# Performance work log

Measured on AMD Instinct MI355X. Metric: run time of the kernel, lower is better.

The kernel has to match this reference:

```python
"""Hybrid streaming-encoder trunk: 4 interleaved residual layers.

Layer i uses token mixer (i mod 2):
  0 -> chunked spatial-gating MLP (gMLP SGU, 128-position causal blocks, 16 channel groups)
  1 -> RWKV-7 time mixing (token shift, data-dependent decay, generalized delta-rule state)
Every layer is followed by a gated ConvFFN channel mixer (causal depthwise conv, width 3).
Pre-RMSNorm before every sub-layer, plain residual adds, one final RMSNorm.

Input  x: (BATCH, SEQ, D_MODEL) float32
Output  : (BATCH, SEQ, D_MODEL)
"""
import jax, jax.numpy as jnp
from jax import lax

D_MODEL = 1024
BATCH = 8
SEQ = 4096
DEPTH = 4

CHUNK = 64
N_MIXERS = 2
N_A_LAYERS = (DEPTH + 1) // 2
N_B_LAYERS = DEPTH // 2

SGU_CHUNK = 2 * CHUNK
SGU_HALF = D_MODEL
SGU_GROUPS = 16
SGU_GROUP_DIM = SGU_HALF // SGU_GROUPS

RWKV_HEAD_DIM = 64
RWKV_HEADS = D_MODEL // RWKV_HEAD_DIM
DECAY_LORA = 64
AAA_LORA = 64
GATE_LORA = 160
GN_EPS = 64e-5
N_SHIFT_MIX = 6

FFN_DIM = 2816
CONV_WIDTH = 3
RMS_EPS = 1e-6


def rms_norm(x, g):
    xf = x.astype(jnp.float32)
    y = xf * lax.rsqrt(jnp.mean(xf * xf, axis=-1, keepdims=True) + RMS_EPS)
    return (y * g.astype(jnp.float32)).astype(x.dtype)


def sgu_mixer(h, w_in, b_in, g_v, w_s, b_s, w_out):
    """gMLP spatial gating: out = (u * (W_s v + b)) W_out, W_s lower-triangular per 128-block."""
    B, S, _ = h.shape
    z = jax.nn.gelu(h @ w_in + b_in, approximate=False)
    u, v = jnp.split(z, 2, axis=-1)
    v = rms_norm(v, g_v)
    n_blk = S // SGU_CHUNK
    v = v.reshape(B, n_blk, SGU_CHUNK, SGU_GROUPS, SGU_GROUP_DIM)
    causal = jnp.tril(jnp.ones((SGU_CHUNK, SGU_CHUNK), dtype=bool))
    w_causal = jnp.where(causal[None], w_s, 0)
    v = jnp.einsum('gts,bnsgc->bntgc', w_causal, v) + b_s.T[None, None, :, :, None]
    y = u * v.reshape(B, S, SGU_HALF)
    return y @ w_out


def token_shift(x):
    return jnp.pad(x, ((0, 0), (1, 0), (0, 0)))[:, :-1]


def wkv7_scan(r, w, k, v, a, b):
    """S_t = S_{t-1} diag(w_t) + (S_{t-1} a_t) b_t^T + v_t k_t^T ; y_t = S_t r_t.
    All inputs (B,S,H,N) float32; state (B,H,N_v,N_k)."""
    B, S, H, N = r.shape

    def step(state, inp):
        r_t, w_t, k_t, v_t, a_t, b_t = inp
        sa = jnp.einsum('bhvk,bhk->bhv', state, a_t)
        state = (state * w_t[:, :, None, :]
                 + sa[..., None] * b_t[:, :, None, :]
                 + v_t[..., None] * k_t[:, :, None, :])
        y_t = jnp.einsum('bhvk,bhk->bhv', state, r_t)
        return state, y_t

    xs = tuple(jnp.swapaxes(t, 0, 1) for t in (r, w, k, v, a, b))
    s0 = jnp.zeros((B, H, N, N), jnp.float32)
    _, ys = lax.scan(step, s0, xs)
    return jnp.swapaxes(ys, 0, 1)


def rwkv7_mixer(h, mu, w_r, w_k, w_v, w_o, w0, w1, w2, a0, a1, a2,
                g1, g2, k_k, k_a, r_k, ln_w, ln_b):
    B, S, D = h.shape
    H, N = RWKV_HEADS, RWKV_HEAD_DIM
    f32 = jnp.float32
    xx = token_shift(h) - h
    xr = h + xx * mu[0]
    xw = h + xx * mu[1]
    xk = h + xx * mu[2]
    xv = h + xx * mu[3]
    xa = h + xx * mu[4]
    xg = h + xx * mu[5]
    r = xr @ w_r
    k = xk @ w_k
    v = xv @ w_v
    w = -jax.nn.softplus(-(w0 + jnp.tanh(xw @ w1) @ w2)) - 0.5
    a = jax.nn.sigmoid(a0 + (xa @ a1) @ a2)
    g = jax.nn.sigmoid(xg @ g1) @ g2

    def heads(t):
        return t.reshape(B, S, H, N).astype(f32)

    kk = heads(k * k_k)
    kk = kk * lax.rsqrt(jnp.maximum(jnp.sum(kk * kk, -1, keepdims=True), 1e-24))
    k = k * (1 + (a - 1) * k_a)
    r_h, k_h, v_h, a_h = heads(r), heads(k), heads(v), heads(a)
    decay = jnp.exp(-jnp.exp(heads(w)))
    y = wkv7_scan(r_h, decay, k_h, v_h, -kk, kk * a_h)
    mean = jnp.mean(y, -1, keepdims=True)
    var = jnp.mean(jnp.square(y - mean), -1, keepdims=True)
    y = ((y - mean) * lax.rsqrt(var + GN_EPS)).reshape(B, S, D)
    y = y * ln_w.astype(f32) + ln_b.astype(f32)
    bonus = jnp.sum(r_h * k_h * r_k.astype(f32), -1, keepdims=True) * v_h
    y = (y + bonus.reshape(B, S, D)).astype(h.dtype)
    return (y * g) @ w_o


def conv_ffn(h, w_up, conv_w, conv_b, w_down):
    """Gated MLP with causal depthwise conv (width 3) between up-projection and activation."""
    S = h.shape[1]
    z = h @ w_up
    zp = jnp.pad(z, ((0, 0), (CONV_WIDTH - 1, 0), (0, 0)))
    z = sum(zp[:, j:j + S] * conv_w[j] for j in range(CONV_WIDTH)) + conv_b
    gate, val = jnp.split(z, 2, axis=-1)
    return (jax.nn.silu(gate) * val) @ w_down


def setup_inputs(seed: int = 0) -> dict:
    key = jax.random.key(seed)
    ks = iter(jax.random.split(key, 40))
    f32 = jnp.float32

    def nrm(shape, scale):
        return jax.random.normal(next(ks), shape, f32) * scale

    def gain(shape):
        return 1.0 + 0.05 * jax.random.normal(next(ks), shape, f32)

    D, NA, NB = D_MODEL, N_A_LAYERS, N_B_LAYERS
    H2, F2 = 2 * SGU_HALF, 2 * FFN_DIM
    return {
        "x": nrm((BATCH, SEQ, D), 1.0),
        "norm_mix_g": gain((DEPTH, D)),
        "norm_ffn_g": gain((DEPTH, D)),
        "norm_final_g": gain((D,)),
        "sgu_w_in": nrm((NA, D, H2), D ** -0.5),
        "sgu_b_in": nrm((NA, H2), 0.02),
        "sgu_g_v": gain((NA, SGU_HALF)),
        "sgu_w_s": nrm((NA, SGU_GROUPS, SGU_CHUNK, SGU_CHUNK), 0.5 * SGU_CHUNK ** -0.5),
        "sgu_b_s": gain((NA, SGU_GROUPS, SGU_CHUNK)),
        "sgu_w_out": nrm((NA, SGU_HALF, D), SGU_HALF ** -0.5),
        "rwkv_mu": jax.random.uniform(next(ks), (NB, N_SHIFT_MIX, D), f32),
        "rwkv_w_r": nrm((NB, D, D), D ** -0.5),
        "rwkv_w_k": nrm((NB, D, D), D ** -0.5),
        "rwkv_w_v": nrm((NB, D, D), D ** -0.5),
        "rwkv_w_o": nrm((NB, D, D), D ** -0.5),
        "rwkv_w0": jax.random.uniform(next(ks), (NB, D), f32, minval=-6.0, maxval=-1.0),
        "rwkv_w1": nrm((NB, D, DECAY_LORA), 0.1 * D ** -0.5),
        "rwkv_w2": nrm((NB, DECAY_LORA, D), 0.1 * DECAY_LORA ** -0.5),
        "rwkv_a0": nrm((NB, D), 0.1),
        "rwkv_a1": nrm((NB, D, AAA_LORA), 0.1 * D ** -0.5),
        "rwkv_a2": nrm((NB, AAA_LORA, D), 0.1 * AAA_LORA ** -0.5),
        "rwkv_g1": nrm((NB, D, GATE_LORA), D ** -0.5),
        "rwkv_g2": nrm((NB, GATE_LORA, D), GATE_LORA ** -0.5),
        "rwkv_k_k": 0.85 + 0.05 * jax.random.normal(next(ks), (NB, D), f32),
        "rwkv_k_a": gain((NB, D)),
        "rwkv_r_k": nrm((NB, RWKV_HEADS, RWKV_HEAD_DIM), 0.1),
        "rwkv_ln_w": gain((NB, D)),
        "rwkv_ln_b": nrm((NB, D), 0.02),
        "ffn_w_up": nrm((DEPTH, D, F2), D ** -0.5),
        "ffn_conv_w": nrm((DEPTH, CONV_WIDTH, F2), CONV_WIDTH ** -0.5),
        "ffn_conv_b": nrm((DEPTH, F2), 0.02),
        "ffn_w_down": nrm((DEPTH, FFN_DIM, D), FFN_DIM ** -0.5),
    }


def reference(x, norm_mix_g, norm_ffn_g, norm_final_g,
              sgu_w_in, sgu_b_in, sgu_g_v, sgu_w_s, sgu_b_s, sgu_w_out,
              rwkv_mu, rwkv_w_r, rwkv_w_k, rwkv_w_v, rwkv_w_o,
              rwkv_w0, rwkv_w1, rwkv_w2, rwkv_a0, rwkv_a1, rwkv_a2,
              rwkv_g1, rwkv_g2, rwkv_k_k, rwkv_k_a, rwkv_r_k, rwkv_ln_w, rwkv_ln_b,
              ffn_w_up, ffn_conv_w, ffn_conv_b, ffn_w_down):
    h = x
    for i in range(DEPTH):
        hn = rms_norm(h, norm_mix_g[i])
        j = i // N_MIXERS
        if i % N_MIXERS == 0:
            h = h + sgu_mixer(hn, sgu_w_in[j], sgu_b_in[j], sgu_g_v[j],
                              sgu_w_s[j], sgu_b_s[j], sgu_w_out[j])
        else:
            h = h + rwkv7_mixer(hn, rwkv_mu[j], rwkv_w_r[j], rwkv_w_k[j], rwkv_w_v[j], rwkv_w_o[j],
                                rwkv_w0[j], rwkv_w1[j], rwkv_w2[j],
                                rwkv_a0[j], rwkv_a1[j], rwkv_a2[j],
                                rwkv_g1[j], rwkv_g2[j], rwkv_k_k[j], rwkv_k_a[j], rwkv_r_k[j],
                                rwkv_ln_w[j], rwkv_ln_b[j])
        h = h + conv_ffn(rms_norm(h, norm_ffn_g[i]), ffn_w_up[i], ffn_conv_w[i],
                         ffn_conv_b[i], ffn_w_down[i])
    return rms_norm(h, norm_final_g)
```

## Files before the change

kernel.hip:

```cpp
#include <hip/hip_runtime.h>
#include <hip/hip_cooperative_groups.h>
#include <cstdio>
#include <cstdint>
#include <cmath>
namespace cg = cooperative_groups;
#ifndef MK_PROBE
#define MK_PROBE 0
#endif
#ifndef MK_PROBE_SEL
#define MK_PROBE_SEL 0
#endif
#ifndef MK_PROBE_MODE
#define MK_PROBE_MODE 1
#endif
namespace pg8 {
#define PG8_LAS __attribute__((address_space(3)))
typedef unsigned short bf16_t;
typedef short bf16x8 __attribute__((ext_vector_type(8)));
typedef float f32x4 __attribute__((ext_vector_type(4)));
typedef float f32x2 __attribute__((ext_vector_type(2)));
typedef unsigned u32x4 __attribute__((ext_vector_type(4)));
typedef unsigned u32x2 __attribute__((ext_vector_type(2)));
constexpr int BM = 256, BK = 64, HALF = 128, HTB = HALF * BK * 2  , STAGE_BYTES = 8 * HTB, NXCD = 8, WGM = 8;

// ... 357 lines not shown
#pragma unroll
        for (int j = 0; j < 4; ++j) { const f32x4 v = xr[64 * j]; s += (v.x * v.x + v.y * v.y) + (v.z * v.z + v.w * v.w); u32x2 w; w.x = cvt_pk_bf16(v.x, v.y); w.y = cvt_pk_bf16(v.z, v.w); br[64 * j] = w; }
        s = wave_sum(s); if (c.lane < 16) ss[(size_t)m * 16 + c.lane] = c.lane == 0 ? s : 0.f;
    }
    phase_static_weights(c, a, 0);
}
__device__ __forceinline__ void phase_static_weights(const Ctx& c, CA a, int j) {
    int rot = 0;
    {
        unsigned char* wj = a->ws + WS_WSTAT + (size_t)j * WJ_STRIDE;
        conv_mat(c, a->in[I_SWIN] + (size_t)j * D * 2048, 2048, D, 2048, D, 2048, (bf16_t*)(wj + WJ_IN), D, 0, 0, a->in[I_NMIX] + (size_t)(2 * j) * D, 1, rot); rot += 512;
        conv_mat(c, a->in[I_SWOUT] + (size_t)j * D * D, D, D, D, D, D, (bf16_t*)(wj + WJ_OUT), D, 0, 0, nullptr, 0, rot); rot += 256;
        const float* mu = a->in[I_MU] + (size_t)j * 6 * D; bf16_t* rkv3 = (bf16_t*)(wj + WJ_RKV); bf16_t* rkv = (bf16_t*)(wj + WJ_RKV + 6 * MiB) - (size_t)3072 * 2048;
#define CONV_BIG(IDX, Q, MUB) do { conv_mat(c, a->in[IDX] + (size_t)j * D * D, D, D, D, D, D, rkv3, 1024, (Q) * 1024, 0, nullptr, 0, rot); rot += 256; } while (0)
        CONV_BIG(I_WR, 0, 0); CONV_BIG(I_WK, 1, 2); CONV_BIG(I_WV, 2, 3);
#undef CONV_BIG
        conv_mat(c, a->in[I_W1] + (size_t)j * D * 64, 64, D, 64, D, 64, rkv, 2048, 3072, 0, mu + 1 * D, 2, rot); rot += 16;
        conv_mat(c, a->in[I_W1] + (size_t)j * D * 64, 64, D, 64, D, 64, rkv, 2048, 3072, 1024, mu + 1 * D, 1, rot); rot += 16;
        conv_mat(c, a->in[I_A1] + (size_t)j * D * 64, 64, D, 64, D, 64, rkv, 2048, 3136, 0, mu + 4 * D, 2, rot); rot += 16;
        conv_mat(c, a->in[I_A1] + (size_t)j * D * 64, 64, D, 64, D, 64, rkv, 2048, 3136, 1024, mu + 4 * D, 1, rot); rot += 16;
        conv_mat(c, nullptr, 0, 0, 0, 2048, 128, rkv, 2048, 3200, 0, nullptr, 0, rot); rot += 64;
        conv_mat(c, a->in[I_G1] + (size_t)j * D * 160, 160, D, 160, D, 256, rkv, 2048, 3328, 0, mu + 5 * D, 2, rot); rot += 64;
        conv_mat(c, a->in[I_G1] + (size_t)j * D * 160, 160, D, 160, D, 256, rkv, 2048, 3328, 1024, mu + 5 * D, 1, rot); rot += 64;
        bf16_t* l2wa = (bf16_t*)(wj + WJ_L2WA);
        conv_mat(c, a->in[I_W2] + (size_t)j * 64 * D, D, 64, D, 64, D, l2wa, 128, 0, 0, nullptr, 0, rot); rot += 16;
        conv_mat(c, nullptr, 0, 0, 0, 64, D, l2wa, 128, 0, 64, nullptr, 0, rot); rot += 16;
        conv_mat(c, nullptr, 0, 0, 0, 64, D, l2wa, 128, 1024, 0, nullptr, 0, rot); rot += 16;
        conv_mat(c, a->in[I_A2] + (size_t)j * 64 * D, D, 64, D, 64, D, l2wa, 128, 1024, 64, nullptr, 0, rot); rot += 16;
        conv_mat(c, a->in[I_G2] + (size_t)j * 160 * D, D, 160, D, 256, D, (bf16_t*)(wj + WJ_L2G), 256, 0, 0, nullptr, 0, rot); rot += 64;
        conv_mat(c, a->in[I_WO] + (size_t)j * D * D, D, D, D, D, D, (bf16_t*)(wj + WJ_O), D, 0, 0, nullptr, 0, rot); rot += 256;
    }
}
__device__ __forceinline__ void phase_ffn_weights(const Ctx& c, CA a, int layer) {
    for (int pn = 0; pn < FF / 128; ++pn) {
        conv_mat(c, a->in[I_FUP] + (size_t)layer * D * FF2 + pn * 128, FF2, D, 128, D, 128, (bf16_t*)(a->ws + WS_WFFN), D, pn * 256, 0, a->in[I_NFFN] + (size_t)layer * D, 1, pn * 64);
        conv_mat(c, a->in[I_FUP] + (size_t)layer * D * FF2 + FF + pn * 128, FF2, D, 128, D, 128, (bf16_t*)(a->ws + WS_WFFN), D, pn * 256 + 128, 0, a->in[I_NFFN] + (size_t)layer * D, 1, pn * 64 + 32);
    }
    conv_mat(c, a->in[I_FDN] + (size_t)layer * FF * D, D, FF, D, FF, D, (bf16_t*)(a->ws + WS_WDOWN), FF, 0, 0, nullptr, 0, 128);
}

__device__ __forceinline__ void phase_sgu_spatial(const Ctx& c, CA a, int j, int rp) {
    typedef short bf16x8 __attribute__((ext_vector_type(8)));
    bf16_t* U = (bf16_t*)(a->ws + P_U); const bf16_t* V = (const bf16_t*)(a->ws + P_SV); bf16_t* UO = rp ? (bf16_t*)(a->ws + P_SV) : U;
    const float* ssv = (const float*)(a->ws + WS_PV);
    LAS bf16_t* WL = (LAS bf16_t*)c.lds; LAS bf16_t* VT = WL + 128 * 136;
    const int g = c.bid & 15;
    const float* Ws = a->in[I_SWS] + ((size_t)j * 16 + g) * 128 * 128; const float* bs = a->in[I_SBS] + ((size_t)j * 16 + g) * 128; const float* gv = a->in[I_SGV] + (size_t)j * D + g * 64;
    __syncthreads();
    { const int t = c.tid >> 2, s0 = (c.tid & 3) * 32; const float* wp = Ws + (size_t)t * 128 + s0;
#pragma unroll
      for (int q = 0; q < 4; ++q) { f32x4 x0 = *(const f32x4*)(wp + 8 * q), x1 = *(const f32x4*)(wp + 8 * q + 4);
#pragma unroll
          for (int e = 0; e < 4; ++e) { if (s0 + 8 * q + e > t) x0[e] = 0.f; if (s0 + 8 * q + 4 + e > t) x1[e] = 0.f; }
          u32x4 w; w.x = cvt_pk_bf16(x0[0], x0[1]); w.y = cvt_pk_bf16(x0[2], x0[3]); w.z = cvt_pk_bf16(x1[0], x1[1]); w.w = cvt_pk_bf16(x1[2], x1[3]);
          *(LAS u32x4*)(WL + t * 136 + s0 + 8 * q) = w; } }
    const int w8 = c.wave, fr = c.lane & 15, fq = c.lane >> 4, t0 = 16 * w8, nk = (w8 >> 1) + 1;
    const int vs = c.tid >> 2, vc = (c.tid & 3) * 16;
    f32x4 gq[4];
#pragma unroll
    for (int e = 0; e < 4; ++e) gq[e] = *(const f32x4*)(gv + vc + 4 * e);
    const float bb = bs[t0 + fr];
    for (int ub = c.bid >> 4; ub < M / 128; ub += c.G >> 4) {
        const int m0 = ub * 128;
        { const bf16_t* vp = V + (size_t)(m0 + vs) * D + g * 64 + vc; const u32x4 v0 = *(const u32x4*)vp, v1 = *(const u32x4*)(vp + 8);
          const float rs = row_rstd(ssv, m0 + vs);
          const unsigned vw[8] = {v0.x, v0.y, v0.z, v0.w, v1.x, v1.y, v1.z, v1.w};
#pragma unroll
          for (int e = 0; e < 8; ++e) { const float lo = bflo(vw[e]) * rs * gq[e >> 1][(2 * e) & 3], hi = bfhi(vw[e]) * rs * gq[e >> 1][(2 * e + 1) & 3];
              const unsigned pk = cvt_pk_bf16(lo, hi);
              VT[(vc + 2 * e) * 136 + vs] = (bf16_t)(pk & 0xffffu); VT[(vc + 2 * e + 1) * 136 + vs] = (bf16_t)(pk >> 16); } }
        __syncthreads();
        f32x4 acc[4];
#pragma unroll
        for (int ct = 0; ct < 4; ++ct) acc[ct] = (f32x4){0.f, 0.f, 0.f, 0.f};
        for (int k = 0; k < nk; ++k) {
            const bf16x8 wf = *(const LAS bf16x8*)(WL + (t0 + fr) * 136 + 32 * k + 8 * fq);
#pragma unroll
            for (int ct = 0; ct < 4; ++ct) { const bf16x8 vf = *(const LAS bf16x8*)(VT + (16 * ct + fr) * 136 + 32 * k + 8 * fq);
                acc[ct] = __builtin_amdgcn_mfma_f32_16x16x32_bf16(vf, wf, acc[ct], 0, 0, 0); }
        }
        { const size_t ro = (size_t)(m0 + t0 + fr) * D + g * 64 + 4 * fq;
#pragma unroll
          for (int ct = 0; ct < 4; ++ct) { const u32x2 uu = *(const u32x2*)(U + ro + 16 * ct); const f32x4 o = acc[ct] + bb;
              u32x2 w; w.x = cvt_pk_bf16(bflo(uu.x) * o[0], bfhi(uu.x) * o[1]); w.y = cvt_pk_bf16(bflo(uu.y) * o[2], bfhi(uu.y) * o[3]);
              *(u32x2*)(UO + ro + 16 * ct) = w; } }
        __syncthreads();
    }
}

__device__ __forceinline__ void phase_ffn_conv(const Ctx& c, CA a, int layer, int half) {
    const bf16_t* Z = (const bf16_t*)(a->ws + P_Z); bf16_t* ACT = (bf16_t*)(a->ws + P_ACT) + (size_t)half * (M / 2) * FF;
    const float* cw = a->in[I_FCW] + (size_t)layer * 3 * FF2; const float* cb = a->in[I_FCB] + (size_t)layer * FF2;
    const int gt = c.bid * 512 + c.tid, NT = c.G * 512;
    for (int idx = gt; idx < (M / 2) * (FF / 8); idx += NT) {
        const int ml = idx / (FF / 8), f = (idx % (FF / 8)) * 8, t = ml & (SEQ - 1);
        float gsum[8], vsum[8];
#pragma unroll
        for (int e = 0; e < 8; ++e) { gsum[e] = cb[f + e]; vsum[e] = cb[FF + f + e]; }
#pragma unroll
        for (int jj = 0; jj < 3; ++jj) { const int dt = 2 - jj; if (t - dt < 0) continue;
            const u32x4 zg = *(const u32x4*)(Z + (size_t)(ml - dt) * FF2 + f), zv = *(const u32x4*)(Z + (size_t)(ml - dt) * FF2 + FF + f);
            const float* wg = cw + (size_t)jj * FF2 + f; const float* wv = wg + FF;
            const unsigned zgw[4] = {zg.x, zg.y, zg.z, zg.w}, zvw[4] = {zv.x, zv.y, zv.z, zv.w};
#pragma unroll
            for (int e = 0; e < 4; ++e) { gsum[2 * e] += wg[2 * e] * bflo(zgw[e]); gsum[2 * e + 1] += wg[2 * e + 1] * bfhi(zgw[e]); vsum[2 * e] += wv[2 * e] * bflo(zvw[e]); vsum[2 * e + 1] += wv[2 * e + 1] * bfhi(zvw[e]); } }
        float o[8];
#pragma unroll
        for (int e = 0; e < 8; ++e) o[e] = gsum[e] * sigmoidf_(gsum[e]) * vsum[e];
        u32x4 w; w.x = cvt_pk_bf16(o[0], o[1]); w.y = cvt_pk_bf16(o[2], o[3]); w.z = cvt_pk_bf16(o[4], o[5]); w.w = cvt_pk_bf16(o[6], o[7]);
        *(u32x4*)(ACT + (size_t)ml * FF + f) = w;
    }
}

__device__ __forceinline__ void phase_rwkv_prep(const Ctx& c, CA a, int layer, int mode) {
    const float* ss = (const float*)(a->ws + WS_PA); const float* g = a->in[I_NMIX] + (size_t)layer * D; const float* mu = a->in[I_MU] + (size_t)(layer >> 1) * 6 * D;
    bf16_t* hn = (bf16_t*)(a->ws + WS_A); bf16_t* X = (bf16_t*)(a->ws + P_LW);
    const int gw = c.bid * 8 + c.wave, NGW = c.G * 8;
    f32x4 gg[4], mr[4], mk[4], mv[4];
#pragma unroll
    for (int j = 0; j < 4; ++j) { gg[j] = *((const f32x4*)g + c.lane + 64 * j); mr[j] = *((const f32x4*)mu + c.lane + 64 * j); mk[j] = *((const f32x4*)(mu + 2 * D) + c.lane + 64 * j); mv[j] = *((const f32x4*)(mu + 3 * D) + c.lane + 64 * j); }
    for (int m = gw + (mode ? M / 2 : 0); m < M; m += NGW) {
        const float rs = row_rstd(ss, m); const int t = m & (SEQ - 1);
        const f32x4* hr = (const f32x4*)(a->out + (size_t)m * D) + c.lane;
        f32x4 cur[4];
#pragma unroll
        for (int j = 0; j < 4; ++j) cur[j] = hr[64 * j] * rs * gg[j];
        if (mode == 0) { const int prow = (m >> 12) * SEQP + PADR + t; u32x2* br = (u32x2*)(hn + (size_t)prow * D) + c.lane;
#pragma unroll
            for (int j = 0; j < 4; ++j) { u32x2 w; w.x = cvt_pk_bf16(cur[j].x, cur[j].y); w.y = cvt_pk_bf16(cur[j].z, cur[j].w); br[64 * j] = w; } }
        if (mode == 1 || m < M / 2) {
            const float rsp = t > 0 ? row_rstd(ss, m - 1) : 0.f; const f32x4* hp = (const f32x4*)(a->out + (size_t)(t > 0 ? m - 1 : m) * D) + c.lane;
            const size_t lo = (size_t)(m & (M / 2 - 1)) * D;
            u32x2* xr = (u32x2*)(X + lo) + c.lane; u32x2* xk = (u32x2*)(X + (size_t)(M / 2) * D + lo) + c.lane; u32x2* xv = (u32x2*)(X + (size_t)M * D + lo) + c.lane;
#pragma unroll
            for (int j = 0; j < 4; ++j) { const f32x4 dl = hp[64 * j] * rsp * gg[j] - cur[j];
                const f32x4 vr = cur[j] + dl * mr[j], vk = cur[j] + dl * mk[j], vv = cur[j] + dl * mv[j]; u32x2 w;
                w.x = cvt_pk_bf16(vr.x, vr.y); w.y = cvt_pk_bf16(vr.z, vr.w); xr[64 * j] = w;
                w.x = cvt_pk_bf16(vk.x, vk.y); w.y = cvt_pk_bf16(vk.z, vk.w); xk[64 * j] = w;
                w.x = cvt_pk_bf16(vv.x, vv.y); w.y = cvt_pk_bf16(vv.z, vv.w); xv[64 * j] = w; }
        }
    }
    if (mode == 0) for (int r = gw; r < BATCH * PADR; r += NGW) { const int prow = (r / PADR) * SEQP + (r % PADR); u32x2* br = (u32x2*)(hn + (size_t)prow * D) + c.lane;
#pragma unroll
        for (int j = 0; j < 4; ++j) br[64 * j] = (u32x2){0u, 0u}; }
}

__device__ __forceinline__ f32x4 bf4(u32x2 w) { return (f32x4){bflo(w.x), bfhi(w.x), bflo(w.y), bfhi(w.y)}; }
__device__ __forceinline__ float hsum4(f32x4 p) { return (p.x + p.y) + (p.z + p.w); }
__device__ __forceinline__ float sum16(float v) { v = sum8(v); v += dpp_f<0x140>(v); return v; }
__device__ __forceinline__ f32x4 bf4lo(u32x4 w) { return (f32x4){bflo(w.x), bfhi(w.x), bflo(w.y), bfhi(w.y)}; }
__device__ __forceinline__ f32x4 bf4hi(u32x4 w) { return (f32x4){bflo(w.z), bfhi(w.z), bflo(w.w), bfhi(w.w)}; }
__device__ __forceinline__ void phase_scan(const Ctx& c, CA a, int j, int rp_out) {
    constexpr int CH = 32, NCH = SEQ / CH, VSZ = CH * 64, YSZ = CH * 32;
    LAS float* BIG = (LAS float*)c.lds; LAS float* VB = BIG + 2 * 5 * VSZ; LAS float* YB = VB + 4 * VSZ; LAS float* BON = YB + 3 * YSZ;
    bf16_t* R = (bf16_t*)(a->ws + P_R); const bf16_t* Kb = (const bf16_t*)(a->ws + P_K); const bf16_t* Vb = (const bf16_t*)(a->ws + P_V);
    const bf16_t* LWb = (const bf16_t*)(a->ws + P_LW); const bf16_t* LAb = (const bf16_t*)(a->ws + P_LA); const bf16_t* Gb = (const bf16_t*)(a->ws + WS_A);
    if (c.G != 256) return;
    const int unit = c.bid, b = unit >> 5, hh = (unit >> 1) & 15, half = unit & 1;
    unsigned long long* slot_own = (unsigned long long*)(a->ws + WS_XS) + (size_t)(j * 256 + unit) * 256; const unsigned long long* slot_par = (const unsigned long long*)(a->ws + WS_XS) + (size_t)(j * 256 + (unit ^ 1)) * 256;
    const bool cons = c.tid < 256;
    __syncthreads();
    if (cons) {
        const int rp = c.tid >> 3, q = c.tid & 7, row = 32 * half + rp;
        f32x4 S0 = (f32x4){0.f, 0.f, 0.f, 0.f}, S1 = S0;
        __builtin_amdgcn_s_setprio(2);
        __syncthreads();
        for (int i = 0; i <= NCH + 1; ++i) {
            if (i < NCH) {
                const LAS float* bg = BIG + (i & 1) * 5 * VSZ + 8 * q;
                const LAS f32x4* pw = (const LAS f32x4*)bg; const LAS f32x4* pa = (const LAS f32x4*)(bg + VSZ); const LAS f32x4* pb = (const LAS f32x4*)(bg + 2 * VSZ);
                const LAS f32x4* pk = (const LAS f32x4*)(bg + 3 * VSZ); const LAS f32x4* pr = (const LAS f32x4*)(bg + 4 * VSZ);
                const LAS float* pv = VB + (i & 3) * VSZ + row; LAS float* py = YB + (i % 3) * YSZ + rp;
                f32x4 a0v = pa[0], a1v = pa[1], w0v = pw[0], w1v = pw[1], b0v = pb[0], b1v = pb[1], k0v = pk[0], k1v = pk[1], r0v = pr[0], r1v = pr[1];
                float vv = pv[0];
#pragma unroll 2
                for (int t = 0; t < CH; ++t) {
                    const int tn = (t + 1) & (CH - 1);
                    const f32x4 na0 = pa[tn * 16], na1 = pa[tn * 16 + 1], nw0 = pw[tn * 16], nw1 = pw[tn * 16 + 1], nb0 = pb[tn * 16], nb1 = pb[tn * 16 + 1],
                                nk0 = pk[tn * 16], nk1 = pk[tn * 16 + 1], nr0 = pr[tn * 16], nr1 = pr[tn * 16 + 1];
                    const float nvv = pv[tn * 64];
                    const float sa = sum8(hsum4(S0 * a0v + S1 * a1v));
                    S0 = S0 * w0v + sa * b0v + vv * k0v; S1 = S1 * w1v + sa * b1v + vv * k1v;
                    const float y = sum8(hsum4(S0 * r0v + S1 * r1v));
                    if (q == 0) py[t * 32] = y;
                    a0v = na0; a1v = na1; w0v = nw0; w1v = nw1; b0v = nb0; b1v = nb1; k0v = nk0; k1v = nk1; r0v = nr0; r1v = nr1; vv = nvv;
                }
            }
            __syncthreads();
        }
        __builtin_amdgcn_s_setprio(0);
    } else {
        const int pt = c.tid - 256, st = pt >> 3, l8 = pt & 7, sc = l8 * 8, ch = hh * 64 + sc;
        const float* pp = a->in[I_W0] + (size_t)j * D + ch; const f32x4 w0a = *(const f32x4*)pp, w0b = *(const f32x4*)(pp + 4);
        pp = a->in[I_A0] + (size_t)j * D + ch; const f32x4 a0a = *(const f32x4*)pp, a0b = *(const f32x4*)(pp + 4);
        pp = a->in[I_KK] + (size_t)j * D + ch; const f32x4 kka = *(const f32x4*)pp, kkb = *(const f32x4*)(pp + 4);
        pp = a->in[I_KA] + (size_t)j * D + ch; const f32x4 kaa = *(const f32x4*)pp, kab = *(const f32x4*)(pp + 4);
        pp = a->in[I_RK] + (size_t)j * D + ch; const f32x4 rka = *(const f32x4*)pp, rkb = *(const f32x4*)(pp + 4);
        const int oc = 4 * l8, cho = hh * 64 + 32 * half + oc;
        const f32x4 lnw = *(const f32x4*)(a->in[I_LNW] + (size_t)j * D + cho), lnb = *(const f32x4*)(a->in[I_LNB] + (size_t)j * D + cho);
        const size_t gbase = ((size_t)b * SEQ + st) * D + ch, obase = ((size_t)b * SEQ + st) * D + cho;
        u32x4 qr = *(const u32x4*)(R + gbase), qk = *(const u32x4*)(Kb + gbase), qv = *(const u32x4*)(Vb + gbase), qlw = *(const u32x4*)(LWb + gbase), qla = *(const u32x4*)(LAb + gbase);
        u32x2 qg = (u32x2){0u, 0u};
#define SCAN_STAGE(n) { \
            f32x4 rr[2] = {bf4lo(qr), bf4hi(qr)}, kk_[2] = {bf4lo(qk), bf4hi(qk)}, vv_[2] = {bf4lo(qv), bf4hi(qv)}, lw_[2] = {bf4lo(qlw), bf4hi(qlw)}, la_[2] = {bf4lo(qla), bf4hi(qla)}; \
            const f32x4 w0_[2] = {w0a, w0b}, a0_[2] = {a0a, a0b}, kkp_[2] = {kka, kkb}, kap_[2] = {kaa, kab}, rkp_[2] = {rka, rkb}; \
            f32x4 dec[2], av[2], kn[2], kp[2]; float n2 = 0.f, bon = 0.f; \
            _Pragma("unroll") for (int h2 = 0; h2 < 2; ++h2) _Pragma("unroll") for (int e = 0; e < 4; ++e) { \
                const float xw = -(w0_[h2][e] + lw_[h2][e]); const float sp = xw > 20.f ? xw : __logf(1.f + __expf(xw)); \
                dec[h2][e] = __expf(-__expf(-sp - 0.5f)); av[h2][e] = __builtin_amdgcn_rcpf(1.f + __expf(-(a0_[h2][e] + la_[h2][e]))); \
                kn[h2][e] = kk_[h2][e] * kkp_[h2][e]; n2 += kn[h2][e] * kn[h2][e]; \
                kp[h2][e] = kk_[h2][e] * (1.f + (av[h2][e] - 1.f) * kap_[h2][e]); bon += rr[h2][e] * kp[h2][e] * rkp_[h2][e]; } \
            n2 = sum8(n2); bon = sum8(bon); const float inv = rsqrtf(fmaxf(n2, 1e-24f)); \
            LAS float* bg = BIG + ((n) & 1) * 5 * VSZ + st * 64 + sc; \
            _Pragma("unroll") for (int h2 = 0; h2 < 2; ++h2) { const f32x4 kq = kn[h2] * inv; \
                *(LAS f32x4*)(bg + 4 * h2) = dec[h2]; *(LAS f32x4*)(bg + VSZ + 4 * h2) = -kq; *(LAS f32x4*)(bg + 2 * VSZ + 4 * h2) = kq * av[h2]; \
                *(LAS f32x4*)(bg + 3 * VSZ + 4 * h2) = kp[h2]; *(LAS f32x4*)(bg + 4 * VSZ + 4 * h2) = rr[h2]; \
                *(LAS f32x4*)(VB + ((n) & 3) * VSZ + st * 64 + sc + 4 * h2) = vv_[h2]; } \
            if (l8 == 0) BON[((n) & 3) * CH + st] = bon; }
#define SCAN_YSTATS(n) \
            const f32x4 y = *(const LAS f32x4*)(YB + ((n) % 3) * YSZ + st * 32 + oc); \
            const float mh = sum8(hsum4(y)) * (1.f / 32.f); const f32x4 d = y - mh; const float m2h = sum8(hsum4(d * d));
        SCAN_STAGE(0)
        { const size_t go = gbase + (size_t)CH * D; qr = *(const u32x4*)(R + go); qk = *(const u32x4*)(Kb + go); qv = *(const u32x4*)(Vb + go); qlw = *(const u32x4*)(LWb + go); qla = *(const u32x4*)(LAb + go); }
        __syncthreads();
        for (int i = 0; i <= NCH + 1; ++i) {
            unsigned long long pw0 = 0ull, pw1 = 0ull; const unsigned long long* pp_ = slot_par + (((i - 2) & 3) * CH + st) * 2;
            if (i >= 2) { pw0 = __hip_atomic_load(pp_, __ATOMIC_RELAXED, __HIP_MEMORY_SCOPE_AGENT); pw1 = __hip_atomic_load(pp_ + 1, __ATOMIC_RELAXED, __HIP_MEMORY_SCOPE_AGENT); }
            if (i >= 1 && i <= NCH) {
                const int n = i - 1;
                SCAN_YSTATS(n)
                if (l8 == 0) { const unsigned long long tg = (unsigned long long)(unsigned)(n + 1) << 32; unsigned long long* sp_ = slot_own + ((n & 3) * CH + st) * 2;
                    __hip_atomic_store(sp_, tg | __float_as_uint(mh), __ATOMIC_RELAXED, __HIP_MEMORY_SCOPE_AGENT); __hip_atomic_store(sp_ + 1, tg | __float_as_uint(m2h), __ATOMIC_RELAXED, __HIP_MEMORY_SCOPE_AGENT); }
            }
            u32x4 nr = qr, nk = qk, nv = qv, nlw = qlw, nla = qla; u32x2 ng = qg;
            if (i + 2 < NCH) { const size_t go = gbase + (size_t)(i + 2) * CH * D; nr = *(const u32x4*)(R + go); nk = *(const u32x4*)(Kb + go); nv = *(const u32x4*)(Vb + go); nlw = *(const u32x4*)(LWb + go); nla = *(const u32x4*)(LAb + go); }
            if (i >= 1 && i <= NCH) ng = *(const u32x2*)(Gb + obase + (size_t)(i - 1) * CH * D);
            if (i + 1 < NCH) { SCAN_STAGE(i + 1) }
            if (i >= 2) {
                const int n = i - 2; const unsigned tag = (unsigned)(n + 1); unsigned sp = 0;
                while ((unsigned)(pw0 >> 32) != tag) { __builtin_amdgcn_s_sleep(1); if (++sp > (1u << 18)) break; pw0 = __hip_atomic_load(pp_, __ATOMIC_RELAXED, __HIP_MEMORY_SCOPE_AGENT); }
                while ((unsigned)(pw1 >> 32) != tag) { __builtin_amdgcn_s_sleep(1); if (++sp > (1u << 18)) break; pw1 = __hip_atomic_load(pp_ + 1, __ATOMIC_RELAXED, __HIP_MEMORY_SCOPE_AGENT); }
                const float mp = __uint_as_float((unsigned)pw0), m2p = __uint_as_float((unsigned)pw1);
                SCAN_YSTATS(n)
                const float mean = 0.5f * (mh + mp), dm = mh - mp; const float rstd = rsqrtf((m2h + m2p + 16.f * dm * dm) * (1.f / 64.f) + GN_EPS);
                const f32x4 v = *(const LAS f32x4*)(VB + (n & 3) * VSZ + st * 64 + 32 * half + oc); const float bon = BON[(n & 3) * CH + st];
                const f32x4 o = ((y - mean) * rstd * lnw + lnb + bon * v) * bf4(qg);
                u32x2 w; w.x = cvt_pk_bf16(o.x, o.y); w.y = cvt_pk_bf16(o.z, o.w);
                *(u32x2*)(R + obase + (size_t)n * CH * D) = w;
            }
            qg = ng; qr = nr; qk = nk; qv = nv; qlw = nlw; qla = nla;
            __syncthreads();
        }
#undef SCAN_STAGE
#undef SCAN_YSTATS
    }
}

__device__ __forceinline__ void phase_final(const Ctx& c, CA a) {
    const float* ss = (const float*)(a->ws + WS_PA); const float* g = a->in[I_NFIN];
    const int gw = c.bid * 8 + c.wave, NGW = c.G * 8;
    f32x4 gg[4];
#pragma unroll
    for (int j = 0; j < 4; ++j) gg[j] = *((const f32x4*)g + c.lane + 64 * j);
    for (int m = gw; m < M; m += NGW) {
        const float rs = row_rstd(ss, m);
        f32x4* hr = (f32x4*)(a->out + (size_t)m * D) + c.lane;
#pragma unroll
        for (int j = 0; j < 4; ++j) hr[64 * j] = hr[64 * j] * rs * gg[j];
    }
}

#define XB_TMO      128
#define XB_XCNT(j)  (256  + 64 * (j))
#define XB_XSUB(j)  (1280 + 64 * (j))
#define XB_XGEN(j)  (2304 + 64 * (j))
#define XB_TOP      3328
#define XB_TOPGEN   3392
#define XCD_BAR_WORDS 3456
#define XB_SPIN_CAP (1u << 18)

__device__ __forceinline__ unsigned xb_ld(unsigned* p)              { return __hip_atomic_load(p, __ATOMIC_RELAXED, __HIP_MEMORY_SCOPE_AGENT); }
__device__ __forceinline__ unsigned xb_add(unsigned* p, unsigned v) { return __hip_atomic_fetch_add(p, v, __ATOMIC_RELAXED, __HIP_MEMORY_SCOPE_AGENT); }
__device__ __forceinline__ unsigned xb_xcc_id() { return (unsigned)__builtin_amdgcn_s_getreg((3 << 11) | 20) & 0xFu; }
#define XB_SPIN(cond, bar) do { unsigned _sp = 0; while (cond) { __builtin_amdgcn_s_sleep(1); \
    if ((++_sp & 255u) == 0u) { if (xb_ld(&(bar)[XB_TMO])) break; if (_sp > XB_SPIN_CAP) { atomicAdd(&(bar)[XB_TMO], 1u); break; } } } } while (0)

struct XcdBarrier {
    unsigned* bar; unsigned x;
    volatile LAS unsigned* st;
};

__device__ __forceinline__ XcdBarrier xcd_barrier_post(unsigned* bar, volatile LAS unsigned* st) {
    XcdBarrier b; b.bar = bar; b.x = xb_xcc_id(); b.st = st;
    if (threadIdx.x == 0) (void)xb_add(&bar[XB_XCNT(b.x)], 1u);
    return b;
}
__device__ __forceinline__ void xcd_barrier_complete(unsigned* bar, unsigned x, unsigned& nloc, unsigned& nx) {
    const unsigned G = gridDim.x * gridDim.y * gridDim.z;
    unsigned sum, cnt, mine, sp = 0u;
    for (;;) {
        sum = 0u; cnt = 0u; mine = 0u;
#pragma unroll
        for (unsigned j = 0; j < 16; ++j) { const unsigned c = xb_ld(&bar[XB_XCNT(j)]); sum += c; cnt += (c > 0u) ? 1u : 0u; mine = (j == x) ? c : mine; }
        if (sum == G) break;
        __builtin_amdgcn_s_sleep(1);
        if ((++sp & 255u) == 0u) { if (xb_ld(&bar[XB_TMO])) break; if (sp > XB_SPIN_CAP) { atomicAdd(&bar[XB_TMO], 1u); break; } }
    }
    nloc = mine > 0u ? mine : 1u; nx = cnt > 0u ? cnt : 1u;
}

__device__ __forceinline__ void xcd_barrier(const XcdBarrier& b) {
    asm volatile("s_waitcnt vmcnt(0)" ::: "memory");
    __syncthreads();
    if (threadIdx.x == 0) {
        unsigned* bar = b.bar;
        __builtin_amdgcn_s_waitcnt(0);
        unsigned nloc = b.st[0], nx = b.st[1];
        if (nloc == 0u) { xcd_barrier_complete(bar, b.x, nloc, nx); b.st[0] = nloc; b.st[1] = nx; }
        const unsigned old = xb_add(&bar[XB_XSUB(b.x)], 1u);
        const unsigned gen = old / nloc;
        if (old + 1u == (gen + 1u) * nloc) {
            __builtin_amdgcn_fence(__ATOMIC_RELEASE, "agent");
            asm volatile("s_waitcnt vmcnt(0)" ::: "memory");
            const unsigned og = xb_add(&bar[XB_TOP], 1u);
            const unsigned tg = og / nx;
            if (og + 1u == (tg + 1u) * nx) xb_add(&bar[XB_TOPGEN], 1u);
            else XB_SPIN(xb_ld(&bar[XB_TOPGEN]) == tg, bar);
            __builtin_amdgcn_fence(__ATOMIC_ACQUIRE, "agent");
            xb_add(&bar[XB_XGEN(b.x)], 1u);
            asm volatile("s_waitcnt vmcnt(0)" ::: "memory");
        } else {
            XB_SPIN(xb_ld(&bar[XB_XGEN(b.x)]) == gen, bar);
            __builtin_amdgcn_fence(__ATOMIC_ACQUIRE, "agent");
            asm volatile("s_waitcnt vmcnt(0)" ::: "memory");
        }
    }
    __syncthreads();
}

constexpr int SLOTS = 11, NPH = 2 + 4 * SLOTS;
__host__ __device__ inline bool phase_active(int p) {
    if (p == 0 || p == NPH - 1) return true;
    const int i = (p - 1) / SLOTS, s = (p - 1) % SLOTS;
    if (s >= 8) return s == 8 || s == 10;
    return (i & 1) ? (s <= 5 || s == 7) : (s < 3);
}

__global__ void __launch_bounds__(512, 2) mk_fwd(Args a_) {
    extern __shared__ __attribute__((aligned(16))) unsigned char lds_raw[];
    int tid_ = threadIdx.x, bid_ = blockIdx.x, G_ = gridDim.x;
    volatile LAS unsigned* xst = (volatile LAS unsigned*)((LAS unsigned char*)lds_raw + 131072 + 64);
    if (tid_ < 2) xst[tid_] = 0u;
    __syncthreads();
    const XcdBarrier xbar = xcd_barrier_post((unsigned*)(a_.ws + WS_CTL), xst);
    CA a = (CA)__builtin_amdgcn_kernarg_segment_ptr();
    const int ph_lo = a_.ph_lo, ph_hi = a_.ph_hi;
    for (int p = ph_lo; p < ph_hi; ++p) {
        if (!phase_active(p)) continue;
        const int PL = (p - 1) / SLOTS, PS = (p - 1) % SLOTS; (void)PL; (void)PS;
        const int nrep = (MK_PROBE && p < NPH - 1 && (MK_PROBE_SEL)) ? 2 : 1;
        for (int rp = 0; rp < nrep; ++rp) {
        if (rp) cg::this_grid().sync();
        asm volatile("" : "+s"(a), "+s"(bid_), "+s"(G_)); asm volatile("" : "+v"(tid_));
        Ctx c; c.lds = (LAS unsigned char*)lds_raw; c.tid = tid_; c.lane = c.tid & 63; c.wave = __builtin_amdgcn_readfirstlane(c.tid >> 6); c.G = G_; c.bid = bid_;
        bf16_t* regA = (bf16_t*)(a->ws + WS_A);
        if (p == 0) phase_prologue(c, a);
        else if (p == NPH - 1) phase_final(c, a);
        else {
            const int layer = (p - 1) / SLOTS, s = (p - 1) % SLOTS, j = layer >> 1;
            unsigned char* wj = a->ws + WS_WSTAT + (size_t)j * WJ_STRIDE;
            float* ss_mix = (float*)(a->ws + WS_PA); float* ss_ffn = (float*)(a->ws + WS_PB); float* ss_next = ss_mix;
            if (s < 8 && !(layer & 1)) {
                if (s == 0) {
                    pg8::Gemm g{regA, (const bf16_t*)(wj + WJ_IN), M, 2048, D, D, 0}; pg8::StaticOrder S; S.init(M / 256, 2048, c.G, c.bid);
                    EpiSguIn E{(bf16_t*)(a->ws + P_U), (bf16_t*)(a->ws + P_SV), ss_mix, a->in[I_SBIN] + (size_t)j * 2048, (float*)(a->ws + WS_PV)};
                    pg8::gemm_phase<EpiSguIn, pg8::StaticOrder, 0, false, true>(c.lds, c.tid, g, S, E);
                } else if (s == 1) { phase_ffn_weights(c, a, layer); phase_sgu_spatial(c, a, j, rp); }
                else {
                    pg8::Gemm g{(const bf16_t*)(a->ws + P_U), (const bf16_t*)(wj + WJ_OUT), M, D, D, D, 0}; pg8::StaticOrder S; S.init(M / 256, D, c.G, c.bid);
                    EpiResid E{layer == 0 ? a->in[I_X] : (const float*)a->out, a->out, regA, ss_ffn};
                    pg8::gemm_phase<EpiResid, pg8::StaticOrder, 0, false, true>(c.lds, c.tid, g, S, E);
                }
            } else if (s < 8) {
                if (s == 0) { phase_rwkv_prep(c, a, layer, 0); phase_ffn_weights(c, a, layer); if (layer == 1) phase_static_weights(c, a, 1); }
                else if (s == 2) phase_rwkv_prep(c, a, layer, 1);
                else if (s == 1 || s == 3) {
                    { pg8::Gemm g{(const bf16_t*)(a->ws + P_LW), (const bf16_t*)(wj + WJ_RKV), M / 2, 3072, D, D, (size_t)(M / 2) * D * 2}; pg8::StaticOrder S; S.init(M / 512, 3072, c.G, c.bid);
                      EpiRkv E{(bf16_t*)(a->ws + P_R), (bf16_t*)(a->ws + P_WA), (bf16_t*)(a->ws + P_GL), s == 3 ? M / 2 : 0, 0};
                      pg8::gemm_phase<EpiRkv, pg8::StaticOrder, 3, false, true>(c.lds, c.tid, g, S, E); }
                    if (s == 1) {
                      asm volatile("" : "+s"(a), "+s"(c.bid), "+s"(c.G), "+s"(wj)); asm volatile("" : "+v"(c.tid));
                      pg8::Gemm g{(const bf16_t*)(a->ws + WS_A), (const bf16_t*)(wj + WJ_RKV + 6 * MiB), M, 512, 2048, D, 0}; pg8::StaticOrder S; S.init(M / 256, 512, c.G, c.bid);
                      EpiRkv E{(bf16_t*)(a->ws + P_R), (bf16_t*)(a->ws + P_WA), (bf16_t*)(a->ws + P_GL), 0, 12};
                      pg8::gemm_phase<EpiRkv, pg8::StaticOrder, 1, true, true>(c.lds, c.tid, g, S, E); }
                } else if (s == 4) {
                    { int kq = 128; asm volatile("" : "+s"(kq)); pg8::Gemm g{(const bf16_t*)(a->ws + P_WA), (const bf16_t*)(wj + WJ_L2WA), M, 2048, kq, kq, 0}; pg8::StaticOrder S; S.init(M / 256, 2048, c.G, c.bid);
                      EpiStore<false> E{(bf16_t*)(a->ws + P_LW), D, 2, (size_t)M * D, nullptr};
                      pg8::gemm_phase<EpiStore<false>, pg8::StaticOrder, 0, false, true>(c.lds, c.tid, g, S, E); }
                    asm volatile("" : "+s"(a), "+s"(c.bid), "+s"(c.G), "+s"(wj)); asm volatile("" : "+v"(c.tid));
                    { int kq = 256; asm volatile("" : "+s"(kq)); pg8::Gemm g{(const bf16_t*)(a->ws + P_GL), (const bf16_t*)(wj + WJ_L2G), M, D, kq, kq, 0}; pg8::StaticOrder S; S.init(M / 256, D, c.G, c.bid);
                      EpiStore<false> E{regA, D, 2, 0, nullptr};
                      pg8::gemm_phase<EpiStore<false>, pg8::StaticOrder, 0, false, true>(c.lds, c.tid, g, S, E); }
                } else if (s == 5) phase_scan(c, a, j, 0);
                else {
                    pg8::Gemm g{(const bf16_t*)(a->ws + P_R), (const bf16_t*)(wj + WJ_O), M, D, D, D, 0}; pg8::StaticOrder S; S.init(M / 256, D, c.G, c.bid);
                    EpiResid E{a->out, a->out, regA, ss_ffn};
                    pg8::gemm_phase<EpiResid, pg8::StaticOrder, 0, false, true>(c.lds, c.tid, g, S, E);
                }
            }
            else if (s == 8) {
                pg8::Gemm g{regA - 2 * D, (const bf16_t*)(a->ws + WS_WFFN), M, FF2, D, D, 0}; pg8::StaticOrder S; S.init(133, FF2, c.G, c.bid);
                EpiFfnUp E{(bf16_t*)(a->ws + P_ACT), ss_ffn, a->in[I_FCW] + (size_t)layer * 3 * FF2, a->in[I_FCB] + (size_t)layer * FF2};
                pg8::gemm_phase<EpiFfnUp, pg8::StaticOrder, 2, false, true>(c.lds, c.tid, g, S, E);
            }
            else {
                pg8::Gemm g{(const bf16_t*)(a->ws + P_ACT), (const bf16_t*)(a->ws + WS_WDOWN), M, D, FF, FF, 0}; pg8::StaticOrder S; S.init(M / 256, D, c.G, c.bid);
                EpiResid E{a->out, a->out, layer == 1 ? regA : (bf16_t*)nullptr, ss_next};
                pg8::gemm_phase<EpiResid, pg8::StaticOrder, 0, false, true>(c.lds, c.tid, g, S, E);
            }
        }
        }
        if (p + 1 < ph_hi) { if (p == 0) cg::this_grid().sync(); else xcd_barrier(xbar); }
    }
}

constexpr int LDS_BYTES = 147456;
#ifndef MK_ONE_LAUNCH
#define MK_ONE_LAUNCH 1
#endif
extern "C" void kernel_launch(void* const* d_in, const int* in_sizes, int n_in, void* d_out, int out_size, void* d_ws, size_t ws_size, hipStream_t stream) {
    static int grid = 0;
    if (grid == 0) {
        if (n_in != 32 || out_size != M * D || ws_size < WS_END) { fprintf(stderr, "kernel_launch: unexpected shapes (n_in %d out %d ws %zu, need %zu)\n", n_in, out_size, ws_size, (size_t)WS_END); grid = -1; return; }
        int dev = 0, cus = 0, per_cu = 0;
        (void)hipGetDevice(&dev); (void)hipDeviceGetAttribute(&cus, hipDeviceAttributeMultiprocessorCount, dev);
        if (hipFuncSetAttribute((const void*)mk_fwd, hipFuncAttributeMaxDynamicSharedMemorySize, LDS_BYTES) != hipSuccess) { fprintf(stderr, "kernel_launch: hipFuncSetAttribute failed\n"); grid = -1; return; }
        (void)hipOccupancyMaxActiveBlocksPerMultiprocessor(&per_cu, (const void*)mk_fwd, 512, LDS_BYTES);
        if (per_cu < 1) per_cu = 1;
        grid = cus * 1;
        (void)hipGetLastError();
    }
    if (grid < 0) return;
    if (hipMemsetAsync((char*)d_ws + WS_CTL, 0, CTL_BYTES, stream) != hipSuccess) { fprintf(stderr, "kernel_launch: memset failed\n"); return; }
    Args a{};
    for (int i = 0; i < 32; ++i) a.in[i] = (const float*)d_in[i];
    a.out = (float*)d_out; a.ws = (unsigned char*)d_ws;
#if MK_ONE_LAUNCH
    a.ph_lo = 0; a.ph_hi = NPH;
    void* args[] = {&a};
    hipError_t e = hipLaunchCooperativeKernel((const void*)mk_fwd, dim3(grid), dim3(512), args, LDS_BYTES, stream);
    if (e != hipSuccess) fprintf(stderr, "cooperative launch failed: %s (grid %d)\n", hipGetErrorString(e), grid);
#else
    for (int p = 0; p < NPH; ++p) { if (!phase_active(p)) continue; a.ph_lo = p; a.ph_hi = p + 1; hipLaunchKernelGGL(mk_fwd, dim3(grid), dim3(512), LDS_BYTES, stream, a); }
#endif
}
```

Before: 6.563 ms.

## Factor RWKV-7 decay into 8-step cumulative products to drop per-step state multiply

The WKV scan's serial loop multiplied the state by the decay vector at every step. The scan now uses a rescaled state within each 8-step block: the producer threads build cumulative log-decay prefix sums through an LDS scratch area and pre-scale a, b, k and r by exp(±cumsum). The consumer then applies the real decay only once per block. This removes one vector multiply from the latency-critical recurrence, at the cost of extra exponentials and LDS traffic in the producer, a shifted LDS layout, and possible overflow or precision loss from the exp(+cum) factors.

```diff
diff --git a/kernel.hip b/kernel.hip
--- a/kernel.hip
+++ b/kernel.hip
@@ -533,7 +533,7 @@
 __device__ __forceinline__ f32x4 bf4hi(u32x4 w) { return (f32x4){bflo(w.z), bfhi(w.z), bflo(w.w), bfhi(w.w)}; }
 __device__ __forceinline__ void phase_scan(const Ctx& c, CA a, int j, int rp_out) {
     constexpr int CH = 32, NCH = SEQ / CH, VSZ = CH * 64, YSZ = CH * 32;
-    LAS float* BIG = (LAS float*)c.lds; LAS float* VB = BIG + 2 * 5 * VSZ; LAS float* YB = VB + 4 * VSZ; LAS float* BON = YB + 3 * YSZ;
+    LAS float* BIG = (LAS float*)c.lds; LAS float* VB = BIG + 2 * 5 * VSZ; LAS float* YB = VB + 4 * VSZ; LAS float* BON = YB + 3 * YSZ; LAS float* SCR = BON + 128;
     bf16_t* R = (bf16_t*)(a->ws + P_R); const bf16_t* Kb = (const bf16_t*)(a->ws + P_K); const bf16_t* Vb = (const bf16_t*)(a->ws + P_V);
     const bf16_t* LWb = (const bf16_t*)(a->ws + P_LW); const bf16_t* LAb = (const bf16_t*)(a->ws + P_LA); const bf16_t* Gb = (const bf16_t*)(a->ws + WS_A);
     if (c.G != 256) return;
@@ -552,19 +552,22 @@
                 const LAS f32x4* pw = (const LAS f32x4*)bg; const LAS f32x4* pa = (const LAS f32x4*)(bg + VSZ); const LAS f32x4* pb = (const LAS f32x4*)(bg + 2 * VSZ);
                 const LAS f32x4* pk = (const LAS f32x4*)(bg + 3 * VSZ); const LAS f32x4* pr = (const LAS f32x4*)(bg + 4 * VSZ);
                 const LAS float* pv = VB + (i & 3) * VSZ + row; LAS float* py = YB + (i % 3) * YSZ + rp;
-                f32x4 a0v = pa[0], a1v = pa[1], w0v = pw[0], w1v = pw[1], b0v = pb[0], b1v = pb[1], k0v = pk[0], k1v = pk[1], r0v = pr[0], r1v = pr[1];
+                f32x4 a0v = pa[0], a1v = pa[1], b0v = pb[0], b1v = pb[1], k0v = pk[0], k1v = pk[1], r0v = pr[0], r1v = pr[1];
                 float vv = pv[0];
-#pragma unroll 2
-                for (int t = 0; t < CH; ++t) {
-                    const int tn = (t + 1) & (CH - 1);
-                    const f32x4 na0 = pa[tn * 16], na1 = pa[tn * 16 + 1], nw0 = pw[tn * 16], nw1 = pw[tn * 16 + 1], nb0 = pb[tn * 16], nb1 = pb[tn * 16 + 1],
-                                nk0 = pk[tn * 16], nk1 = pk[tn * 16 + 1], nr0 = pr[tn * 16], nr1 = pr[tn * 16 + 1];
-                    const float nvv = pv[tn * 64];
-                    const float sa = sum8(hsum4(S0 * a0v + S1 * a1v));
-                    S0 = S0 * w0v + sa * b0v + vv * k0v; S1 = S1 * w1v + sa * b1v + vv * k1v;
-                    const float y = sum8(hsum4(S0 * r0v + S1 * r1v));
-                    if (q == 0) py[t * 32] = y;
-                    a0v = na0; a1v = na1; w0v = nw0; w1v = nw1; b0v = nb0; b1v = nb1; k0v = nk0; k1v = nk1; r0v = nr0; r1v = nr1; vv = nvv;
+                for (int t8 = 0; t8 < CH; t8 += 8) {
+#pragma unroll
+                    for (int u = 0; u < 8; ++u) {
+                        const int t = t8 + u, tn = (t + 1) & (CH - 1);
+                        const f32x4 na0 = pa[tn * 16], na1 = pa[tn * 16 + 1], nb0 = pb[tn * 16], nb1 = pb[tn * 16 + 1],
+                                    nk0 = pk[tn * 16], nk1 = pk[tn * 16 + 1], nr0 = pr[tn * 16], nr1 = pr[tn * 16 + 1];
+                        const float nvv = pv[tn * 64];
+                        const float sa = sum8(hsum4(S0 * a0v + S1 * a1v));
+                        S0 = S0 + sa * b0v + vv * k0v; S1 = S1 + sa * b1v + vv * k1v;
+                        const float y = sum8(hsum4(S0 * r0v + S1 * r1v));
+                        if (q == 0) py[t * 32] = y;
+                        if (u == 7) { S0 = S0 * pw[t * 16]; S1 = S1 * pw[t * 16 + 1]; }
+                        a0v = na0; a1v = na1; b0v = nb0; b1v = nb1; k0v = nk0; k1v = nk1; r0v = nr0; r1v = nr1; vv = nvv;
+                    }
                 }
             }
             __syncthreads();
@@ -588,14 +591,20 @@
             f32x4 dec[2], av[2], kn[2], kp[2]; float n2 = 0.f, bon = 0.f; \
             _Pragma("unroll") for (int h2 = 0; h2 < 2; ++h2) _Pragma("unroll") for (int e = 0; e < 4; ++e) { \
                 const float xw = -(w0_[h2][e] + lw_[h2][e]); const float sp = xw > 20.f ? xw : __logf(1.f + __expf(xw)); \
-                dec[h2][e] = __expf(-__expf(-sp - 0.5f)); av[h2][e] = __builtin_amdgcn_rcpf(1.f + __expf(-(a0_[h2][e] + la_[h2][e]))); \
+                dec[h2][e] = __expf(-sp - 0.5f); av[h2][e] = __builtin_amdgcn_rcpf(1.f + __expf(-(a0_[h2][e] + la_[h2][e]))); \
                 kn[h2][e] = kk_[h2][e] * kkp_[h2][e]; n2 += kn[h2][e] * kn[h2][e]; \
                 kp[h2][e] = kk_[h2][e] * (1.f + (av[h2][e] - 1.f) * kap_[h2][e]); bon += rr[h2][e] * kp[h2][e] * rkp_[h2][e]; } \
             n2 = sum8(n2); bon = sum8(bon); const float inv = rsqrtf(fmaxf(n2, 1e-24f)); \
+            LAS float* scr = SCR + (pt >> 6) * 512; *(LAS f32x4*)(scr + (st & 7) * 64 + sc) = dec[0]; *(LAS f32x4*)(scr + (st & 7) * 64 + sc + 4) = dec[1]; \
+            f32x4 cum[2] = {(f32x4){0.f, 0.f, 0.f, 0.f}, (f32x4){0.f, 0.f, 0.f, 0.f}}; \
+            asm volatile("s_waitcnt lgkmcnt(0)" ::: "memory"); \
+            for (int t2 = 0; t2 <= (st & 7); ++t2) { cum[0] += *(const LAS f32x4*)(scr + t2 * 64 + sc); cum[1] += *(const LAS f32x4*)(scr + t2 * 64 + sc + 4); } \
+            asm volatile("s_waitcnt lgkmcnt(0)" ::: "memory"); \
             LAS float* bg = BIG + ((n) & 1) * 5 * VSZ + st * 64 + sc; \
-            _Pragma("unroll") for (int h2 = 0; h2 < 2; ++h2) { const f32x4 kq = kn[h2] * inv; \
-                *(LAS f32x4*)(bg + 4 * h2) = dec[h2]; *(LAS f32x4*)(bg + VSZ + 4 * h2) = -kq; *(LAS f32x4*)(bg + 2 * VSZ + 4 * h2) = kq * av[h2]; \
-                *(LAS f32x4*)(bg + 3 * VSZ + 4 * h2) = kp[h2]; *(LAS f32x4*)(bg + 4 * VSZ + 4 * h2) = rr[h2]; \
+            _Pragma("unroll") for (int h2 = 0; h2 < 2; ++h2) { const f32x4 kq = kn[h2] * inv; f32x4 Pt, Pp, Pi; \
+                _Pragma("unroll") for (int e = 0; e < 4; ++e) { Pt[e] = __expf(-cum[h2][e]); Pp[e] = __expf(dec[h2][e] - cum[h2][e]); Pi[e] = __expf(cum[h2][e]); } \
+                *(LAS f32x4*)(bg + 4 * h2) = Pt; *(LAS f32x4*)(bg + VSZ + 4 * h2) = -kq * Pp; *(LAS f32x4*)(bg + 2 * VSZ + 4 * h2) = kq * av[h2] * Pi; \
+                *(LAS f32x4*)(bg + 3 * VSZ + 4 * h2) = kp[h2] * Pi; *(LAS f32x4*)(bg + 4 * VSZ + 4 * h2) = rr[h2] * Pt; \
                 *(LAS f32x4*)(VB + ((n) & 3) * VSZ + st * 64 + sc + 4 * h2) = vv_[h2]; } \
             if (l8 == 0) BON[((n) & 3) * CH + st] = bon; }
 #define SCAN_YSTATS(n) \
@@ -730,7 +739,7 @@
 __global__ void __launch_bounds__(512, 2) mk_fwd(Args a_) {
     extern __shared__ __attribute__((aligned(16))) unsigned char lds_raw[];
     int tid_ = threadIdx.x, bid_ = blockIdx.x, G_ = gridDim.x;
-    volatile LAS unsigned* xst = (volatile LAS unsigned*)((LAS unsigned char*)lds_raw + 131072 + 64);
+    volatile LAS unsigned* xst = (volatile LAS unsigned*)((LAS unsigned char*)lds_raw + 144000);
     if (tid_ < 2) xst[tid_] = 0u;
     __syncthreads();
     const XcdBarrier xbar = xcd_barrier_post((unsigned*)(a_.ws + WS_CTL), xst);
```

Result: no change. 6.511 ms (-0.8%).
